# Kernel tuning notes

Measured on AMD Instinct MI355X. Metric: run time of the kernel, lower is better.

The kernel has to match this reference:

```python
"""One hybrid post-norm decoder layer (Hymba-style parallel head groups).

Mixer sublayer: one combined input projection D_MODEL -> [S5 channels | MoBA q | k | v].
  Head group A: S5 diagonal complex SSM (32 channel groups x 16 channels, each driving a
    64-dim complex diagonal state, ZOH, associative scan), Re(C.state)+D*u, then GELU+GLU.
  Head group B: MoBA block-sparse causal attention (8 heads x 64, NoPE, blocks of 256,
    top-3 fully-past blocks chosen by q.mean(k) plus own causal block, gathered).
  Outputs are concatenated over head groups into one output projection.
Channel sublayer: PEER product-key retrieval over 128^2 single-neuron experts.
Residual: DeepNorm post-norm, x <- LayerNorm(alpha*x + sublayer(x)).

Input  x: (BATCH, SEQ, D_MODEL) float32.  Output: (BATCH, SEQ, D_MODEL).
"""
import math
import jax, jax.numpy as jnp
from jax import lax

D_MODEL = 1024
BATCH = 4
SEQ = 8192
DEPTH = 1

D_SSM = 512
SSM_GROUP = 16
N_SSM_GROUPS = D_SSM // SSM_GROUP
SSM_STATE = 64
N_ATT_HEADS = 8
ATT_HEAD_DIM = 64
D_ATT = N_ATT_HEADS * ATT_HEAD_DIM
D_MIX = D_SSM + D_ATT
D_IN_PROJ = D_SSM + 3 * D_ATT
MOBA_BLOCK = 256
MOBA_TOPK = 3
Q_CHUNK = 32
PEER_HEADS = 8
PEER_KEY_DIM = 256
PEER_HALF = PEER_KEY_DIM // 2
PEER_N_KEYS = 128
PEER_N_EXPERTS = PEER_N_KEYS * PEER_N_KEYS
PEER_TOPK = 16
TOKEN_CHUNK = 128
LN_EPS = 1e-5
DN_ALPHA = (2.0 * DEPTH) ** 0.25
DN_BETA = (8.0 * DEPTH) ** -0.25
NEG = -1e30


def _layernorm(x, g, b):
    xf = x.astype(jnp.float32)
    mu = jnp.mean(xf, axis=-1, keepdims=True)
    var = jnp.mean(jnp.square(xf - mu), axis=-1, keepdims=True)
    y = (xf - mu) * lax.rsqrt(var + LN_EPS) * g.astype(jnp.float32) + b.astype(jnp.float32)
    return y.astype(x.dtype)


def _diag_op(e1, e2):
    a1, b1 = e1
    a2, b2 = e2
    return a1 * a2, a2 * b1 + b2


def _s5(u, a_re, a_im, log_dt, b_re, b_im, c_re, c_im, d_skip, w_glu):
    bsz, L, _ = u.shape
    uf = u.astype(jnp.float32).reshape(bsz, L, N_SSM_GROUPS, SSM_GROUP)
    lam = lax.complex(a_re.astype(jnp.float32), a_im.astype(jnp.float32))
    dt = jnp.exp(log_dt.astype(jnp.float32))[:, None]
    lam_bar = jnp.exp(lam * dt)
    b_c = lax.complex(b_re.astype(jnp.float32), b_im.astype(jnp.float32))
    b_bar = ((lam_bar - 1.0) / lam)[:, :, None] * b_c
    bu = jnp.einsum('blgh,gph->blgp', uf.astype(jnp.complex64), b_bar)
    a = jnp.broadcast_to(lam_bar, (1, L) + lam_bar.shape)
    _, states = lax.associative_scan(_diag_op, (a, bu), axis=1)
    c_c = lax.complex(c_re.astype(jnp.float32), c_im.astype(jnp.float32))
    y = jnp.real(jnp.einsum('blgp,ghp->blgh', states, c_c)) + d_skip.astype(jnp.float32) * uf
    y = jax.nn.gelu(y.reshape(bsz, L, D_SSM))
    y = y * jax.nn.sigmoid(y @ w_glu.astype(jnp.float32))
    return y.astype(u.dtype)


def _moba(q, k, v):
    bsz, L, _ = q.shape
    n_blk = -(-L // MOBA_BLOCK)
    lp = n_blk * MOBA_BLOCK
    pad = lp - L

    def heads(t):
        t = jnp.pad(t, ((0, 0), (0, pad), (0, 0)))
        return t.reshape(bsz, lp, N_ATT_HEADS, ATT_HEAD_DIM).transpose(0, 2, 1, 3)

    qh, kh, vh = heads(q), heads(k), heads(v)
    kb = kh.reshape(bsz, N_ATT_HEADS, n_blk, MOBA_BLOCK, ATT_HEAD_DIM)
    vb = vh.reshape(bsz, N_ATT_HEADS, n_blk, MOBA_BLOCK, ATT_HEAD_DIM)
    kmean = jnp.mean(kb.astype(jnp.float32), axis=3)
    n_sel = min(MOBA_TOPK, n_blk)
    n_chunks = lp // Q_CHUNK
    qc = qh.reshape(bsz, N_ATT_HEADS, n_chunks, Q_CHUNK, ATT_HEAD_DIM).transpose(2, 0, 1, 3, 4)
    bi = jnp.arange(bsz)[:, None, None, None]
    hi = jnp.arange(N_ATT_HEADS)[None, :, None, None]
    blk_ids = jnp.arange(n_blk)
    scale = ATT_HEAD_DIM ** -0.5

    def chunk(args):
        c, qq = args
        start = c * Q_CHUNK
        own = start // MOBA_BLOCK
        q_pos = start + jnp.arange(Q_CHUNK)
        qf = qq.astype(jnp.float32)
        gate = jnp.einsum('bhqd,bhnd->bhqn', qf, kmean)
        gate = jnp.where(blk_ids < own, gate, NEG)
        _, sel = lax.top_k(gate, n_sel)
        valid = sel < own
        ks = kb[bi, hi, sel].astype(jnp.float32)
        vs = vb[bi, hi, sel].astype(jnp.float32)
        s_sel = jnp.einsum('bhqd,bhqskd->bhqsk', qf, ks) * scale
        s_sel = jnp.where(valid[..., None], s_sel, NEG)
        s_sel = s_sel.reshape(bsz, N_ATT_HEADS, Q_CHUNK, n_sel * MOBA_BLOCK)
        ko = lax.dynamic_index_in_dim(kb, own, axis=2, keepdims=False).astype(jnp.float32)
        vo = lax.dynamic_index_in_dim(vb, own, axis=2, keepdims=False).astype(jnp.float32)
        k_pos = own * MOBA_BLOCK + jnp.arange(MOBA_BLOCK)
        s_own = jnp.einsum('bhqd,bhkd->bhqk', qf, ko) * scale
        s_own = jnp.where(k_pos[None, :] <= q_pos[:, None], s_own, NEG)
        p = jax.nn.softmax(jnp.concatenate([s_sel, s_own], axis=-1), axis=-1)
        p_sel = p[..., :n_sel * MOBA_BLOCK].reshape(bsz, N_ATT_HEADS, Q_CHUNK, n_sel, MOBA_BLOCK)
        p_own = p[..., n_sel * MOBA_BLOCK:]
        o = jnp.einsum('bhqsk,bhqskd->bhqd', p_sel, vs) + jnp.einsum('bhqk,bhkd->bhqd', p_own, vo)
        return o.astype(qq.dtype)

    out = lax.map(chunk, (jnp.arange(n_chunks), qc))
    out = out.transpose(1, 2, 0, 3, 4).reshape(bsz, N_ATT_HEADS, lp, ATT_HEAD_DIM)[:, :, :L]
    return out.transpose(0, 2, 1, 3).reshape(bsz, L, D_ATT)


def _hybrid_mixer(h, w_in, a_re, a_im, log_dt, b_re, b_im, c_re, c_im, d_skip, w_glu, w_out):
    proj = h @ w_in
    u = proj[..., :D_SSM]
    q = proj[..., D_SSM:D_SSM + D_ATT]
    k = proj[..., D_SSM + D_ATT:D_SSM + 2 * D_ATT]
    v = proj[..., D_SSM + 2 * D_ATT:]
    y_ssm = _s5(u, a_re, a_im, log_dt, b_re, b_im, c_re, c_im, d_skip, w_glu)
    y_att = _moba(q, k, v)
    return jnp.concatenate([y_ssm, y_att], axis=-1) @ w_out


def _peer(h, w_q, sub_keys, expert_u, expert_v):
    bsz, L, d = h.shape
    n_tok = bsz * L
    xt = h.reshape(n_tok // TOKEN_CHUNK, TOKEN_CHUNK, d)

    def chunk(xc):
        q = (xc @ w_q).astype(jnp.float32).reshape(TOKEN_CHUNK, PEER_HEADS, 2, PEER_HALF)
        s = jnp.einsum('thcd,hcnd->thcn', q, sub_keys.astype(jnp.float32))
        s1, i1 = lax.top_k(s[:, :, 0], PEER_TOPK)
        s2, i2 = lax.top_k(s[:, :, 1], PEER_TOPK)
        cand = (s1[..., :, None] + s2[..., None, :]).reshape(TOKEN_CHUNK, PEER_HEADS, PEER_TOPK * PEER_TOPK)
        cidx = (i1[..., :, None] * PEER_N_KEYS + i2[..., None, :]).reshape(TOKEN_CHUNK, PEER_HEADS, PEER_TOPK * PEER_TOPK)
        top, pos = lax.top_k(cand, PEER_TOPK)
        eidx = jnp.take_along_axis(cidx, pos, axis=-1)
        g = jax.nn.softmax(top, axis=-1)
        u = expert_u[eidx].astype(jnp.float32)
        act = jax.nn.gelu(jnp.einsum('td,thkd->thk', xc.astype(jnp.float32), u))
        out = jnp.einsum('thk,thkd->td', g * act, expert_v[eidx].astype(jnp.float32))
        return out.astype(xc.dtype)

    return lax.map(chunk, xt).reshape(bsz, L, d)


def setup_inputs(seed: int = 0) -> dict:
    key = jax.random.key(seed)
    ks = jax.random.split(key, 20)
    f32 = jnp.float32
    G, P, H = N_SSM_GROUPS, SSM_STATE, SSM_GROUP
    x = jax.random.normal(ks[0], (BATCH, SEQ, D_MODEL), f32)
    w_in = jax.random.normal(ks[1], (DEPTH, D_MODEL, D_IN_PROJ), f32) * D_MODEL ** -0.5
    ssm_a_re = -0.5 + 0.01 * jax.random.normal(ks[2], (DEPTH, G, P), f32)
    ssm_a_im = jnp.pi * jnp.arange(P, dtype=f32)[None, None, :] + 0.01 * jax.random.normal(ks[3], (DEPTH, G, P), f32)
    ssm_log_dt = jax.random.uniform(ks[4], (DEPTH, G), f32, math.log(1e-3), math.log(1e-1))
    ssm_b_re = jax.random.normal(ks[5], (DEPTH, G, P, H), f32) * (2.0 * H) ** -0.5
    ssm_b_im = jax.random.normal(ks[6], (DEPTH, G, P, H), f32) * (2.0 * H) ** -0.5
    ssm_c_re = jax.random.normal(ks[7], (DEPTH, G, H, P), f32) * (2.0 * P) ** -0.5
    ssm_c_im = jax.random.normal(ks[8], (DEPTH, G, H, P), f32) * (2.0 * P) ** -0.5
    ssm_d = jax.random.normal(ks[9], (DEPTH, G, H), f32)
    ssm_w_glu = jax.random.normal(ks[10], (DEPTH, D_SSM, D_SSM), f32) * D_SSM ** -0.5
    w_out = jax.random.normal(ks[11], (DEPTH, D_MIX, D_MODEL), f32) * (D_MIX ** -0.5) * DN_BETA
    ln1_g = 1.0 + 0.02 * jax.random.normal(ks[12], (DEPTH, D_MODEL), f32)
    ln1_b = 0.02 * jax.random.normal(ks[13], (DEPTH, D_MODEL), f32)
    peer_w_q = jax.random.normal(ks[14], (DEPTH, D_MODEL, PEER_HEADS * PEER_KEY_DIM), f32) * D_MODEL ** -0.5
    peer_sub_keys = jax.random.normal(ks[15], (DEPTH, PEER_HEADS, 2, PEER_N_KEYS, PEER_HALF), f32) * PEER_HALF ** -0.5
    peer_u = jax.random.normal(ks[16], (DEPTH, PEER_N_EXPERTS, D_MODEL), f32) * D_MODEL ** -0.5
    peer_v = jax.random.normal(ks[17], (DEPTH, PEER_N_EXPERTS, D_MODEL), f32) * DN_BETA * PEER_HEADS ** -0.5
    ln2_g = 1.0 + 0.02 * jax.random.normal(ks[18], (DEPTH, D_MODEL), f32)
    ln2_b = 0.02 * jax.random.normal(ks[19], (DEPTH, D_MODEL), f32)
    return {"x": x, "w_in": w_in, "ssm_a_re": ssm_a_re, "ssm_a_im": ssm_a_im,
            "ssm_log_dt": ssm_log_dt, "ssm_b_re": ssm_b_re, "ssm_b_im": ssm_b_im,
            "ssm_c_re": ssm_c_re, "ssm_c_im": ssm_c_im, "ssm_d": ssm_d,
            "ssm_w_glu": ssm_w_glu, "w_out": w_out, "ln1_g": ln1_g, "ln1_b": ln1_b,
            "peer_w_q": peer_w_q, "peer_sub_keys": peer_sub_keys, "peer_u": peer_u,
            "peer_v": peer_v, "ln2_g": ln2_g, "ln2_b": ln2_b}


def reference(x, w_in, ssm_a_re, ssm_a_im, ssm_log_dt, ssm_b_re, ssm_b_im, ssm_c_re, ssm_c_im,
              ssm_d, ssm_w_glu, w_out, ln1_g, ln1_b, peer_w_q, peer_sub_keys, peer_u, peer_v,
              ln2_g, ln2_b):
    h = x
    for l in range(DEPTH):
        mix = _hybrid_mixer(h, w_in[l], ssm_a_re[l], ssm_a_im[l], ssm_log_dt[l], ssm_b_re[l],
                            ssm_b_im[l], ssm_c_re[l], ssm_c_im[l], ssm_d[l], ssm_w_glu[l], w_out[l])
        h = _layernorm(DN_ALPHA * h + mix, ln1_g[l], ln1_b[l])
        ffn = _peer(h, peer_w_q[l], peer_sub_keys[l], peer_u[l], peer_v[l])
        h = _layernorm(DN_ALPHA * h + ffn, ln2_g[l], ln2_b[l])
    return h
```

## Files before the change

### kernel.hip

```cpp
#include <hip/hip_runtime.h>
#include <hip/hip_cooperative_groups.h>
#include <cstdio>
#include <cstdint>
namespace cg = cooperative_groups;

#ifndef PROBE_DUP
#define PROBE_DUP -1
#endif
#define DI __device__ __forceinline__
#define RBLK ((int)blockIdx.x)
#define RGRID ((int)gridDim.x)
#define RTID ((int)threadIdx.x)
#define VHALF (RTID >> 8)
#define VT (RTID & 255)
#define VB (RBLK * 2 + VHALF)
#define NVB (RGRID * 2)
constexpr int VLDS = 70912;

typedef unsigned short u16;
using bf16x8 = __attribute__((ext_vector_type(8))) short;
using f32x4  = __attribute__((ext_vector_type(4))) float;
using f32x16 = __attribute__((ext_vector_type(16))) float;
typedef _Float16 h2 __attribute__((ext_vector_type(2)));
typedef _Float16 h8 __attribute__((ext_vector_type(8)));

constexpr int NTOK = 32768, DM = 1024, SEQ = 8192;
constexpr float ALPHA = 1.189207115002721f;
constexpr size_t MB = 1u << 20;
constexpr size_t OFF_QB = 0, OFF_KB = 32 * MB, OFF_UH = 0, OFF_VH = 32 * MB;
constexpr size_t OFF_UQ = 0, OFF_VQ = 16 * MB, OFF_US = 32 * MB, OFF_VS = 33 * MB;
constexpr size_t OFF_XQ = 400 * MB, OFF_SX = 432 * MB, OFF_W2 = 434 * MB, OFF_E2 = 450 * MB, OFF_ZP = 160 * MB;
constexpr size_t OFF_XB = 64 * MB, OFF_YB = 64 * MB, OFF_H1H = 64 * MB;
constexpr size_t OFF_OPART = 128 * MB, OFF_LSE = 256 * MB, OFF_Z1 = 128 * MB, OFF_QP = 128 * MB, OFF_EIDX = 128 * MB, OFF_G = 144 * MB;
constexpr size_t OFF_WY = 260 * MB, OFF_WST = 332 * MB, OFF_SLOC = 340 * MB, OFF_LIST = 348 * MB;
constexpr size_t OFF_H1B = 256 * MB, OFF_ST = 256 * MB;
constexpr size_t OFF_WINT = 384 * MB, OFF_WQT = 388 * MB, OFF_WOT = 392 * MB, OFF_WGT = 394 * MB, OFF_SKB = 394 * MB + 512 * 1024;
constexpr size_t OFF_KTAB = 395 * MB, OFF_KMEAN = 397 * MB, OFF_GCOUNT = 397 * MB + 256 * 1024;
constexpr size_t OFF_VT = 400 * MB, OFF_CAT = 400 * MB, OFF_UG = 464 * MB;
constexpr size_t WS_NEED = 500 * MB;
constexpr size_t OFF_BAR = 398 * MB;
constexpr int UGLD = 1152;
constexpr int LDS_BYTES = 2 * 70912 + 16;

struct Params {
  const float *x, *w_in, *a_re, *a_im, *log_dt, *b_re, *b_im, *c_re, *c_im, *dsk, *w_glu, *w_out, *ln1g, *ln1b, *w_q, *subk, *pu, *pv, *ln2g, *ln2b;
  float* out;
  char* ws;
};

typedef __bf16 bf2_t __attribute__((ext_vector_type(2)));
typedef float f2_t __attribute__((ext_vector_type(2)));
DI unsigned pack2bf(float a, float b) { const f2_t v = {a, b}; return __builtin_bit_cast(unsigned, __builtin_convertvector(v, bf2_t)); }
DI u16 f2bf(float x) { return (u16)(pack2bf(x, 0.f) & 0xffffu); }
DI float bf2f(u16 b) { return __uint_as_float(((unsigned)b) << 16); }
DI float gelu_t(float x) { float u = 0.7978845608028654f * (x + 0.044715f * x * x * x); float e = __expf(2.f * u); float t = 1.f - 2.f / (1.f + e); return 0.5f * x * (1.f + t); }
DI float2 cmul(float2 a, float2 b) { return make_float2(a.x * b.x - a.y * b.y, a.x * b.y + a.y * b.x); }
DI float2 cexpf2(float re, float im) { float e = expf(re); float s, c; sincosf(im, &s, &c); return make_float2(e * c, e * s); }
DI float dpp_row_sum_f0(float v) {
  v += __int_as_float(__builtin_amdgcn_update_dpp(0, __float_as_int(v), 0xB1, 0xF, 0xF, true));
  v += __int_as_float(__builtin_amdgcn_update_dpp(0, __float_as_int(v), 0x4E, 0xF, 0xF, true));
  v += __int_as_float(__builtin_amdgcn_update_dpp(0, __float_as_int(v), 0x141, 0xF, 0xF, true));
  v += __int_as_float(__builtin_amdgcn_update_dpp(0, __float_as_int(v), 0x140, 0xF, 0xF, true));
  return v;
}
DI float rl_f(float v, int l) { return __int_as_float(__builtin_amdgcn_readlane(__float_as_int(v), l)); }
DI float wave_sum(float v) { v = dpp_row_sum_f0(v); return (rl_f(v, 0) + rl_f(v, 16)) + (rl_f(v, 32) + rl_f(v, 48)); }
DI float wave_max(float v) {
  v = fmaxf(v, __int_as_float(__builtin_amdgcn_update_dpp(0, __float_as_int(v), 0xB1, 0xF, 0xF, true)));
  v = fmaxf(v, __int_as_float(__builtin_amdgcn_update_dpp(0, __float_as_int(v), 0x4E, 0xF, 0xF, true)));
  v = fmaxf(v, __int_as_float(__builtin_amdgcn_update_dpp(0, __float_as_int(v), 0x141, 0xF, 0xF, true)));
  v = fmaxf(v, __int_as_float(__builtin_amdgcn_update_dpp(0, __float_as_int(v), 0x140, 0xF, 0xF, true)));
  return fmaxf(fmaxf(rl_f(v, 0), rl_f(v, 16)), fmaxf(rl_f(v, 32), rl_f(v, 48)));
}

template <bool SWAP, class Epi>
DI void gemm_tile(const u16* __restrict__ Ag, long lda, const u16* __restrict__ Bg, long ldb, int ka0, int ka1, int kb0, int kb1, char* shm, Epi&& epi) {
  const int tid = VT, wid = tid >> 6, lane = tid & 63, wr = wid >> 1, wc = wid & 1, fr = lane & 15, fq = lane >> 4;
  const int na = ka1 - ka0, nk = na + (kb1 - kb0);
  f32x4 acc[4][4];
#pragma unroll
  for (int m = 0; m < 4; ++m)
#pragma unroll
    for (int n = 0; n < 4; ++n) acc[m][n] = f32x4{0.f, 0.f, 0.f, 0.f};
  auto stage = [&](int buf, int kt) {
    char* SA = shm + buf * 32768; char* SB = SA + 16384;
#pragma unroll
    for (int i = 0; i < 4; ++i) {
      const int q = i * 256 + tid, r = q >> 3, c16 = (q & 7) ^ ((r >> 1) & 7);
      __builtin_amdgcn_global_load_lds((const unsigned*)(Ag + (long)r * lda + kt * 64 + c16 * 8), (__attribute__((address_space(3))) unsigned*)(SA + q * 16), 16, 0, 0);
      __builtin_amdgcn_global_load_lds((const unsigned*)(Bg + (long)r * ldb + kt * 64 + c16 * 8), (__attribute__((address_space(3))) unsigned*)(SB + q * 16), 16, 0, 0);
    }
  };
  stage(0, ka0 < ka1 ? ka0 : kb0);
  for (int i = 0; i < nk; ++i) {
    asm volatile("s_waitcnt vmcnt(0)" ::: "memory");
    __syncthreads();
    if (i + 1 < nk) { const int j = i + 1; stage(j & 1, j < na ? ka0 + j : kb0 + (j - na)); }
    const char* SA = shm + (i & 1) * 32768; const char* SB = SA + 16384;
#pragma unroll
    for (int ks = 0; ks < 2; ++ks) {
      bf16x8 At[4], Bt[4];
#pragma unroll
      for (int m = 0; m < 4; ++m) {
        const int ra = wr * 64 + m * 16 + fr, rb = wc * 64 + m * 16 + fr;
        At[m] = *reinterpret_cast<const bf16x8*>(SA + ra * 128 + (((ks * 4 + fq) ^ ((ra >> 1) & 7)) * 16));
        Bt[m] = *reinterpret_cast<const bf16x8*>(SB + rb * 128 + (((ks * 4 + fq) ^ ((rb >> 1) & 7)) * 16));
      }
#pragma unroll
      for (int m = 0; m < 4; ++m)
#pragma unroll
        for (int n = 0; n < 4; ++n) acc[m][n] = SWAP ? __builtin_amdgcn_mfma_f32_16x16x32_bf16(Bt[n], At[m], acc[m][n], 0, 0, 0) : __builtin_amdgcn_mfma_f32_16x16x32_bf16(At[m], Bt[n], acc[m][n], 0, 0, 0);
    }
  }
  __syncthreads();
#pragma unroll
  for (int m = 0; m < 4; ++m)
#pragma unroll
    for (int n = 0; n < 4; ++n) { if (SWAP) epi(wr * 64 + m * 16 + fr, wc * 64 + n * 16 + fq * 4, acc[m][n]); else epi(wr * 64 + m * 16 + fq * 4, wc * 64 + n * 16 + fr, acc[m][n]); }
}

template <class Epi>
DI void gemm_tile256(const u16* __restrict__ Ag, long lda, const u16* __restrict__ Bg, long ldb, int nk, char* shm, Epi&& epi) {
  const int tid = RTID, wid = tid >> 6, lane = tid & 63, wr = wid >> 2, wc = wid & 3, fr = lane & 15, fq = lane >> 4;
  f32x4 acc[8][4];
#pragma unroll
  for (int m = 0; m < 8; ++m)
#pragma unroll
    for (int n = 0; n < 4; ++n) acc[m][n] = f32x4{0.f, 0.f, 0.f, 0.f};
  const int q0 = tid, q1 = 512 + tid;
  const int r0 = q0 >> 2, r1 = q1 >> 2, c0 = (q0 & 3) ^ ((r0 >> 2) & 3), c1 = (q1 & 3) ^ ((r1 >> 2) & 3);
  const u16* a0 = Ag + (long)r0 * lda + c0 * 8; const u16* a1 = Ag + (long)r1 * lda + c1 * 8;
  const u16* b0 = Bg + (long)r0 * ldb + c0 * 8; const u16* b1 = Bg + (long)r1 * ldb + c1 * 8;
  auto stage = [&](int j) {
    char* SA = shm + (j & 3) * 32768; char* SB = SA + 16384;
    __builtin_amdgcn_global_load_lds((const unsigned*)(a0 + j * 32), (__attribute__((address_space(3))) unsigned*)(SA + q0 * 16), 16, 0, 0);
    __builtin_amdgcn_global_load_lds((const unsigned*)(a1 + j * 32), (__attribute__((address_space(3))) unsigned*)(SA + q1 * 16), 16, 0, 0);
    __builtin_amdgcn_global_load_lds((const unsigned*)(b0 + j * 32), (__attribute__((address_space(3))) unsigned*)(SB + q0 * 16), 16, 0, 0);
    __builtin_amdgcn_global_load_lds((const unsigned*)(b1 + j * 32), (__attribute__((address_space(3))) unsigned*)(SB + q1 * 16), 16, 0, 0);
  };
  __syncthreads();
  stage(0);
  if (nk > 1) stage(1);
  if (nk > 2) stage(2);
  for (int i = 0; i < nk; ++i) {
    if (i + 2 < nk) asm volatile("s_waitcnt vmcnt(8)" ::: "memory");
    else if (i + 1 < nk) asm volatile("s_waitcnt vmcnt(4)" ::: "memory");
    else asm volatile("s_waitcnt vmcnt(0)" ::: "memory");
    __builtin_amdgcn_s_barrier();
    __builtin_amdgcn_sched_barrier(0);
    const char* SA = shm + (i & 3) * 32768; const char* SB = SA + 16384;
    bf16x8 At[8], Bt[4];
#pragma unroll
    for (int n = 0; n < 4; ++n) { const int rb = wc * 64 + n * 16 + fr; Bt[n] = *reinterpret_cast<const bf16x8*>(SB + rb * 64 + ((fq ^ ((rb >> 2) & 3)) * 16)); }
#pragma unroll
    for (int m = 0; m < 8; ++m) { const int ra = wr * 128 + m * 16 + fr; At[m] = *reinterpret_cast<const bf16x8*>(SA + ra * 64 + ((fq ^ ((ra >> 2) & 3)) * 16)); }
    if (i + 3 < nk) stage(i + 3);
#pragma unroll
    for (int m = 0; m < 8; ++m)
#pragma unroll
      for (int n = 0; n < 4; ++n) acc[m][n] = __builtin_amdgcn_mfma_f32_16x16x32_bf16(Bt[n], At[m], acc[m][n], 0, 0, 0);
  }
  __syncthreads();
#pragma unroll
  for (int m = 0; m < 8; ++m)
#pragma unroll
    for (int n = 0; n < 4; ++n) epi(wr * 128 + m * 16 + fr, wc * 64 + n * 16 + fq * 4, acc[m][n]);
}

DI int xcd_tile(int q, int x, int C) { if (C >= 8) { const int cpx = C >> 3; return (q / cpx) * C + x * cpx + q % cpx; } const int rpx = 8 / C; return (q * rpx + x / C) * C + (x % C); }
#define TILE_LOOP(tile, N, C)                                                                                          \
  for (int q0_ = (RBLK >> 3) * 2, tile = 0;                                                                            \
       q0_ < (N) / 8 && ((tile = xcd_tile((q0_ + VHALF < (N) / 8 ? q0_ + VHALF : q0_), RBLK & 7, (C))), true);          \
       q0_ += (RGRID >> 3) * 2)

DI void transpose_bf16(const float* __restrict__ src, int K, int N, u16* __restrict__ dst) {
  const long total = (long)(K / 8) * N;
  for (long idx = (long)VB * 256 + VT; idx < total; idx += (long)NVB * 256) {
    int n = (int)(idx % N), k8 = (int)(idx / N);
    unsigned w[4];
#pragma unroll
    for (int j = 0; j < 4; ++j) w[j] = pack2bf(src[(long)(k8 * 8 + 2 * j) * N + n], src[(long)(k8 * 8 + 2 * j + 1) * N + n]);
    *reinterpret_cast<uint4*>(dst + (long)n * K + k8 * 8) = make_uint4(w[0], w[1], w[2], w[3]);
  }
}
DI void cvt_bf16(const float* __restrict__ src, long n, u16* __restrict__ dst) {
  for (long idx = (long)VB * 256 + VT; idx < n / 8; idx += (long)NVB * 256) {
    float4 a = reinterpret_cast<const float4*>(src)[idx * 2], b = reinterpret_cast<const float4*>(src)[idx * 2 + 1];
    reinterpret_cast<uint4*>(dst)[idx] = make_uint4(pack2bf(a.x, a.y), pack2bf(a.z, a.w), pack2bf(b.x, b.y), pack2bf(b.z, b.w));
  }
}
DI void cvt_f16(const float* __restrict__ src, long n, _Float16* __restrict__ dst) {
  for (long idx = (long)VB * 256 + VT; idx < n / 8; idx += (long)NVB * 256) {
    float4 a = reinterpret_cast<const float4*>(src)[idx * 2], b = reinterpret_cast<const float4*>(src)[idx * 2 + 1];
    h8 o; o[0] = (_Float16)a.x; o[1] = (_Float16)a.y; o[2] = (_Float16)a.z; o[3] = (_Float16)a.w; o[4] = (_Float16)b.x; o[5] = (_Float16)b.y; o[6] = (_Float16)b.z; o[7] = (_Float16)b.w;
    reinterpret_cast<h8*>(dst)[idx] = o;
  }
}
DI float2 ssm_f(const Params& P, int g, int p, float dt) {
  float ar = P.a_re[g * 64 + p], ai = P.a_im[g * 64 + p];
  float2 lb = cexpf2(ar * dt, ai * dt);
  float nr = lb.x - 1.f, ni = lb.y, den = ar * ar + ai * ai;
  return make_float2((nr * ar + ni * ai) / den, (ni * ar - nr * ai) / den);
}

DI void phase0(const Params& P, char* smem) {
  char* ws = P.ws;
  cvt_bf16(P.x, (long)NTOK * DM, (u16*)(ws + OFF_XB));
  transpose_bf16(P.w_in, 1024, 2048, (u16*)(ws + OFF_WINT));
  transpose_bf16(P.w_glu, 512, 512, (u16*)(ws + OFF_WGT));
  transpose_bf16(P.w_out, 1024, 1024, (u16*)(ws + OFF_WOT));
  transpose_bf16(P.w_q, 1024, 2048, (u16*)(ws + OFF_WQT));
  cvt_bf16(P.subk, 8 * 2 * 128 * 128, (u16*)(ws + OFF_SKB));
  const long gtid = (long)VB * 256 + VT, gstride = (long)NVB * 256;
  {
    u16* Wst = (u16*)(ws + OFF_WST);
    for (long idx = gtid; idx < 32L * 64 * 64; idx += gstride) {
      const int g = (int)(idx >> 12), p = (int)(idx >> 6) & 63, j = (int)idx & 63;
      const float dt = expf(P.log_dt[g]);
      const float ar = P.a_re[g * 64 + p], ai = P.a_im[g * 64 + p];
      const float d = (float)(63 - j);
      const float2 E = cmul(cexpf2(ar * dt * d, ai * dt * d), ssm_f(P, g, p, dt));
      unsigned wr_[8], wi_[8];
#pragma unroll
      for (int q = 0; q < 8; ++q) {
        const float2 v0 = cmul(E, make_float2(P.b_re[(g * 64 + p) * 16 + 2 * q], P.b_im[(g * 64 + p) * 16 + 2 * q]));
        const float2 v1 = cmul(E, make_float2(P.b_re[(g * 64 + p) * 16 + 2 * q + 1], P.b_im[(g * 64 + p) * 16 + 2 * q + 1]));
        wr_[q] = pack2bf(v0.x, v1.x); wi_[q] = pack2bf(v0.y, v1.y);
      }
      uint4* dr = reinterpret_cast<uint4*>(Wst + ((long)g * 128 + 2 * p) * 1024 + j * 16);
      uint4* di = reinterpret_cast<uint4*>(Wst + ((long)g * 128 + 2 * p + 1) * 1024 + j * 16);
      dr[0] = make_uint4(wr_[0], wr_[1], wr_[2], wr_[3]); dr[1] = make_uint4(wr_[4], wr_[5], wr_[6], wr_[7]);
      di[0] = make_uint4(wi_[0], wi_[1], wi_[2], wi_[3]); di[1] = make_uint4(wi_[4], wi_[5], wi_[6], wi_[7]);
    }
  }
  {
    u16* Wy = (u16*)(ws + OFF_WY);
    for (long idx = gtid; idx < 32L * 64 * 64; idx += gstride) {
      const int g = (int)(idx >> 12), i = (int)(idx >> 6) & 63, p = (int)idx & 63;
      const float dt = expf(P.log_dt[g]);
      const float ar = P.a_re[g * 64 + p], ai = P.a_im[g * 64 + p];
      const float d = (float)(i + 1);
      const float2 E = cexpf2(ar * dt * d, ai * dt * d);
#pragma unroll
      for (int h = 0; h < 16; ++h) {
        const float2 z = cmul(make_float2(P.c_re[(g * 16 + h) * 64 + p], P.c_im[(g * 16 + h) * 64 + p]), E);
        *reinterpret_cast<unsigned*>(Wy + ((long)g * 1024 + i * 16 + h) * UGLD + 1024 + 2 * p) = pack2bf(z.x, -z.y);
      }
    }
  }
  {
    float* Ktab = (float*)(ws + OFF_KTAB);
    float2* Es = (float2*)smem;
    for (int item0 = RBLK * 2; item0 < 32 * 64; item0 += RGRID * 2) {
      const int item = item0 + VHALF;
      int g = item >> 6, d = item & 63, tid = VT;
      if (tid < 64) {
        float dt = expf(P.log_dt[g]);
        float ar = P.a_re[g * 64 + tid], ai = P.a_im[g * 64 + tid];
        Es[tid] = cmul(cexpf2(ar * dt * (float)d, ai * dt * (float)d), ssm_f(P, g, tid, dt));
      }
      __syncthreads();
      int h = tid >> 4, hp = tid & 15;
      float s = 0.f;
      for (int p = 0; p < 64; ++p) {
        float2 T = cmul(Es[p], make_float2(P.b_re[(g * 64 + p) * 16 + hp], P.b_im[(g * 64 + p) * 16 + hp]));
        s += P.c_re[(g * 16 + h) * 64 + p] * T.x - P.c_im[(g * 16 + h) * 64 + p] * T.y;
      }
      Ktab[((g * 64 + d) * 16 + h) * 16 + hp] = s;
      __syncthreads();
    }
  }
  {
    int* gcount = (int*)(ws + OFF_GCOUNT);
    for (long idx = gtid; idx < 1024; idx += gstride) gcount[idx] = 0;
  }
}

DI void phase1(const Params& P, char* smem) {
  char* ws = P.ws;
  const u16* xb = (const u16*)(ws + OFF_XB);
  const u16* WinT = (const u16*)(ws + OFF_WINT);
  u16* UG = (u16*)(ws + OFF_UG); u16* Qb = (u16*)(ws + OFF_QB); u16* Kb = (u16*)(ws + OFF_KB); u16* Vt = (u16*)(ws + OFF_VT);
  for (int q = RBLK >> 3; q < 128; q += RGRID >> 3) {
    const int brow = q * 256, bcol = (RBLK & 7) * 256;
    gemm_tile256(xb + (long)brow * 1024, 1024, WinT + (long)bcol * 1024, 1024, 32, smem, [&](int row, int col0, f32x4 v) {
      const int r = brow + row, c = bcol + col0;
      const uint2 pk = make_uint2(pack2bf(v[0], v[1]), pack2bf(v[2], v[3]));
      if (bcol < 512) {
        const int g = c >> 4, hp = c & 15, m = r >> 6, j = r & 63;
        *reinterpret_cast<uint2*>(UG + ((long)g * 512 + m) * UGLD + j * 16 + hp) = pk;
      } else if (bcol < 1024) {
        *reinterpret_cast<uint2*>(Qb + (long)r * 512 + (c - 512)) = pk;
      } else if (bcol < 1536) {
        *reinterpret_cast<uint2*>(Kb + (long)r * 512 + (c - 1024)) = pk;
      } else {
        const int hd = c - 1536, b = r >> 13, l = r & 8191;
#pragma unroll
        for (int j = 0; j < 4; ++j) Vt[((long)(b * 512 + hd + j)) * 8192 + l] = f2bf(v[j]);
      }
    });
  }
  {
    const float* Ktab = (const float*)(ws + OFF_KTAB);
    u16* Wy = (u16*)(ws + OFF_WY);
    for (long idx = (long)VB * 256 + VT; idx < 32L * 1024 * 128; idx += (long)NVB * 256) {
      int g = (int)(idx >> 17), n = (int)(idx >> 7) & 1023, k8 = (int)idx & 127, i = n >> 4, h = n & 15, j = k8 >> 1, hp0 = (k8 & 1) * 8;
      if (k8 * 8 >= ((n >> 7) + 1) * 128) continue;
      uint4 o = make_uint4(0, 0, 0, 0);
      if (j <= i) {
        const float4* kp = reinterpret_cast<const float4*>(Ktab + ((g * 64 + (i - j)) * 16 + h) * 16 + hp0);
        float4 a = kp[0], b = kp[1];
        o = make_uint4(pack2bf(a.x, a.y), pack2bf(a.z, a.w), pack2bf(b.x, b.y), pack2bf(b.z, b.w));
      }
      *reinterpret_cast<uint4*>(Wy + ((long)g * 1024 + n) * UGLD + k8 * 8) = o;
    }
  }
}

DI void phase2(const Params& P, char* smem) {
  char* ws = P.ws;
  const u16* UG = (const u16*)(ws + OFF_UG); const u16* Wst = (const u16*)(ws + OFF_WST);
  float* Sloc = (float*)(ws + OFF_SLOC);
  for (int tile0 = RBLK * 2; tile0 < 32 * 4; tile0 += RGRID * 2) {
    const int tile = tile0 + VHALF;
    const int g = tile >> 2, brow = (tile & 3) * 128;
    gemm_tile<true>(UG + ((long)g * 512 + brow) * UGLD, UGLD, Wst + (long)g * 128 * 1024, 1024, 0, 16, 0, 0, smem, [&](int row, int col0, f32x4 v) {
      *reinterpret_cast<float4*>(Sloc + ((long)g * 512 + brow + row) * 128 + col0) = make_float4(v[0], v[1], v[2], v[3]);
    });
  }
  const u16* Kb = (const u16*)(ws + OFF_KB);
  float* kmean = (float*)(ws + OFF_KMEAN);
  float* red = (float*)smem;
  for (int item0 = RBLK * 2; item0 < 1024; item0 += RGRID * 2) {
    const int item = item0 + VHALF;
    const int bh = item >> 5, n = item & 31, b = bh >> 3, h = bh & 7, tid = VT, d = tid & 63, part = tid >> 6;
    float s = 0.f;
    for (int kk = 0; kk < 64; ++kk) s += bf2f(Kb[((long)(b * 8192 + n * 256 + part * 64 + kk)) * 512 + h * 64 + d]);
    red[tid] = s;
    __syncthreads();
    if (tid < 64) kmean[(bh * 32 + n) * 64 + tid] = (red[tid] + red[tid + 64] + red[tid + 128] + red[tid + 192]) * (1.f / 256.f);
    __syncthreads();
  }
}

DI void phase3(const Params& P, char* smem) {
  char* ws = P.ws;
  {
    u16* UG = (u16*)(ws + OFF_UG); const float* Sloc = (const float*)(ws + OFF_SLOC);
    for (int id = VB * 256 + VT; id < 8192; id += NVB * 256) {
      const int p = id & 63, b = (id >> 6) & 3, g = id >> 8;
      const float dt = expf(P.log_dt[g]);
      const float ar = P.a_re[g * 64 + p], ai = P.a_im[g * 64 + p];
      const float2 lamT = cexpf2(ar * dt * 64.f, ai * dt * 64.f);
      float2 s = make_float2(0.f, 0.f);
      for (int c0 = 0; c0 < 128; c0 += 16) {
        const long m0 = (long)g * 512 + b * 128 + c0;
        float2 loc[16];
#pragma unroll
        for (int k = 0; k < 16; ++k) loc[k] = *reinterpret_cast<const float2*>(Sloc + (m0 + k) * 128 + 2 * p);
#pragma unroll
        for (int k = 0; k < 16; ++k) {
          *reinterpret_cast<unsigned*>(UG + (m0 + k) * UGLD + 1024 + 2 * p) = pack2bf(s.x, s.y);
          s = cmul(lamT, s); s.x += loc[k].x; s.y += loc[k].y;
        }
      }
    }
  }
  {
    const u16* Qb = (const u16*)(ws + OFF_QB);
    const float* kmean = (const float*)(ws + OFF_KMEAN);
    int* gcount = (int*)(ws + OFF_GCOUNT);
    u16* list = (u16*)(ws + OFF_LIST);
    float* km = (float*)smem;
    int* cnt = (int*)(smem + 31 * 64 * 4);
    int* base = cnt + 32;
    for (int item0 = RBLK * 2; item0 < 1024; item0 += RGRID * 2) {
      const int item = item0 + VHALF;
      const int bh = item >> 5, own = (item & 512) ? 31 - (item & 31) : (item & 31), b = bh >> 3, h = bh & 7, tid = VT;
      const bool act = own > 0;
      if (act) for (int i = tid; i < own * 64; i += 256) km[i] = kmean[bh * 32 * 64 + i];
      if (tid < 32) cnt[tid] = 0;
      __syncthreads();
      const int l = own * 256 + tid;
      float v0 = -3e38f, v1 = -3e38f, v2 = -3e38f; int n0 = 0, n1 = 0, n2 = 0;
      if (act) {
        const u16* qrow = Qb + ((long)(b * 8192 + l)) * 512 + h * 64;
        float q[64];
#pragma unroll
        for (int c8 = 0; c8 < 8; ++c8) {
          uint4 w = *reinterpret_cast<const uint4*>(qrow + c8 * 8);
          q[c8 * 8 + 0] = __uint_as_float(w.x << 16); q[c8 * 8 + 1] = __uint_as_float(w.x & 0xffff0000u);
          q[c8 * 8 + 2] = __uint_as_float(w.y << 16); q[c8 * 8 + 3] = __uint_as_float(w.y & 0xffff0000u);
          q[c8 * 8 + 4] = __uint_as_float(w.z << 16); q[c8 * 8 + 5] = __uint_as_float(w.z & 0xffff0000u);
          q[c8 * 8 + 6] = __uint_as_float(w.w << 16); q[c8 * 8 + 7] = __uint_as_float(w.w & 0xffff0000u);
        }
        for (int n = 0; n < own; ++n) {
          float sacc = 0.f;
#pragma unroll
          for (int d = 0; d < 64; ++d) sacc += q[d] * km[n * 64 + d];
          if (sacc > v2) {
            if (sacc > v1) { v2 = v1; n2 = n1; if (sacc > v0) { v1 = v0; n1 = n0; v0 = sacc; n0 = n; } else { v1 = sacc; n1 = n; } }
            else { v2 = sacc; n2 = n; }
          }
        }
      }
      const int nsel = own < 3 ? own : 3;
      int p0 = 0, p1 = 0, p2 = 0;
      if (nsel > 0) p0 = atomicAdd(&cnt[n0], 1);
      if (nsel > 1) p1 = atomicAdd(&cnt[n1], 1);
      if (nsel > 2) p2 = atomicAdd(&cnt[n2], 1);
      __syncthreads();
      if (tid < 32) base[tid] = cnt[tid] > 0 ? atomicAdd(&gcount[bh * 32 + tid], cnt[tid]) : 0;
      __syncthreads();
      if (nsel > 0) list[((long)(bh * 32 + n0)) * 8192 + base[n0] + p0] = (u16)((l << 2) | 0);
      if (nsel > 1) list[((long)(bh * 32 + n1)) * 8192 + base[n1] + p1] = (u16)((l << 2) | 1);
      if (nsel > 2) list[((long)(bh * 32 + n2)) * 8192 + base[n2] + p2] = (u16)((l << 2) | 2);
      __syncthreads();
    }
  }
}

DI float xor32_max(float v) { const auto r = __builtin_amdgcn_permlane32_swap(__float_as_uint(v), __float_as_uint(v), false, false); return fmaxf(__uint_as_float(r[0]), __uint_as_float(r[1])); }
DI float xor32_sum(float v) { const auto r = __builtin_amdgcn_permlane32_swap(__float_as_uint(v), __float_as_uint(v), false, false); return __uint_as_float(r[0]) + __uint_as_float(r[1]); }
DI int crow(int i, int hh) { return (i & 3) + 8 * (i >> 2) + 4 * hh; }

DI void attn_task(const Params& P, int bh, int n, int t, int lane, const char* Ks, const char* Vs) {
  char* ws = P.ws;
  const u16* Qb = (const u16*)(ws + OFF_QB);
  const int* gcount = (const int*)(ws + OFF_GCOUNT); const u16* list = (const u16*)(ws + OFF_LIST);
  u16* Opart = (u16*)(ws + OFF_OPART); float* Lse = (float*)(ws + OFF_LSE);
  const int b = bh >> 3, h = bh & 7, r = lane & 31, hh = lane >> 5;
  const bool own = t < 8;
  int lq, slot; bool valid = true;
  if (own) { lq = n * 256 + t * 32 + r; slot = 3; }
  else {
    const int cnt = gcount[bh * 32 + n], idx = (t - 8) * 32 + r;
    valid = idx < cnt;
    const int e = list[((long)(bh * 32 + n)) * 8192 + (valid ? idx : 0)];
    lq = e >> 2; slot = e & 3;
  }
  bf16x8 qf[4];
  {
    const u16* qrow = Qb + ((long)(b * 8192 + lq)) * 512 + h * 64 + 8 * hh;
#pragma unroll
    for (int s = 0; s < 4; ++s) qf[s] = *reinterpret_cast<const bf16x8*>(qrow + 16 * s);
  }
  float m_run = -1e30f, l_run = 0.f;
  f32x16 O0, O1;
#pragma unroll
  for (int i = 0; i < 16; ++i) { O0[i] = 0.f; O1[i] = 0.f; }
  const int nkt = own ? (t + 1) : 8;
  for (int kt = 0; kt < nkt; ++kt) {
    const int kbase = n * 256 + kt * 32;
    const int krow = kt * 32 + r;
    f32x16 S;
#pragma unroll
    for (int i = 0; i < 16; ++i) S[i] = 0.f;
#pragma unroll
    for (int s = 0; s < 4; ++s) {
      const bf16x8 kf = *reinterpret_cast<const bf16x8*>(Ks + krow * 128 + (((2 * s + hh) ^ ((krow >> 1) & 7)) * 16));
      S = __builtin_amdgcn_mfma_f32_32x32x16_bf16(kf, qf[s], S, 0, 0, 0);
    }
    const bool diag = own && (kt == t);
    constexpr float SC2 = 0.125f * 1.4426950408889634f;
    float mx = -1e30f;
#pragma unroll
    for (int i = 0; i < 16; ++i) {
      if (diag && (kbase + crow(i, hh) > lq)) S[i] = -1e30f;
      mx = fmaxf(mx, S[i]);
    }
    mx = xor32_max(mx);
    const float m_new = fmaxf(m_run, mx * SC2);
    const float alpha = __builtin_amdgcn_exp2f(m_run - m_new);
    float rs = 0.f;
#pragma unroll
    for (int i = 0; i < 16; ++i) { float pv = __builtin_amdgcn_exp2f(fmaf(S[i], SC2, -m_new)); S[i] = pv; rs += pv; }
    rs = xor32_sum(rs);
    l_run = l_run * alpha + rs; m_run = m_new;
    if (__ballot(alpha != 1.f)) {
#pragma unroll
      for (int i = 0; i < 16; ++i) { O0[i] *= alpha; O1[i] *= alpha; }
    }
#pragma unroll
    for (int s = 0; s < 2; ++s) {
      const uint4 ppk = make_uint4(pack2bf(S[8 * s], S[8 * s + 1]), pack2bf(S[8 * s + 2], S[8 * s + 3]), pack2bf(S[8 * s + 4], S[8 * s + 5]), pack2bf(S[8 * s + 6], S[8 * s + 7]));
      const bf16x8 pf = __builtin_bit_cast(bf16x8, ppk);
#pragma unroll
      for (int dt = 0; dt < 2; ++dt) {
        const char* vp = Vs + (dt * 32 + r) * 528 + (kt * 32 + 16 * s + 4 * hh) * 2;
        const uint2 lo = *reinterpret_cast<const uint2*>(vp), hi = *reinterpret_cast<const uint2*>(vp + 16);
        const uint4 vv = make_uint4(lo.x, lo.y, hi.x, hi.y);
        if (dt == 0) O0 = __builtin_amdgcn_mfma_f32_32x32x16_bf16(__builtin_bit_cast(bf16x8, vv), pf, O0, 0, 0, 0);
        else O1 = __builtin_amdgcn_mfma_f32_32x32x16_bf16(__builtin_bit_cast(bf16x8, vv), pf, O1, 0, 0, 0);
      }
    }
  }
  if (valid) {
    const float inv = 1.f / l_run;
    const long rowid = ((long)(b * 8192 + lq) * 8 + h) * 4 + slot;
    u16* op = Opart + rowid * 64;
#pragma unroll
    for (int gq = 0; gq < 4; ++gq) {
      *reinterpret_cast<uint2*>(op + 8 * gq + 4 * hh) = make_uint2(pack2bf(O0[4 * gq] * inv, O0[4 * gq + 1] * inv), pack2bf(O0[4 * gq + 2] * inv, O0[4 * gq + 3] * inv));
      *reinterpret_cast<uint2*>(op + 32 + 8 * gq + 4 * hh) = make_uint2(pack2bf(O1[4 * gq] * inv, O1[4 * gq + 1] * inv), pack2bf(O1[4 * gq + 2] * inv, O1[4 * gq + 3] * inv));
    }
    if (hh == 0) Lse[rowid] = (m_run + __log2f(l_run)) * 0.6931471805599453f;
  }
}

DI void phase4(const Params& P, char* smem) {
  char* ws = P.ws;
  const u16* UG = (const u16*)(ws + OFF_UG); const u16* Wy = (const u16*)(ws + OFF_WY);
  u16* Yb = (u16*)(ws + OFF_YB);
  TILE_LOOP(tile, 32 * 4 * 8, 8) {
    const int trow = tile >> 3, g = (trow >> 5) * 8 + (tile & 7), brow = (trow & 3) * 128, cidx = (trow >> 2) & 7, bcol = ((trow & 64) ? 7 - cidx : cidx) * 128;
    gemm_tile<true>(UG + ((long)g * 512 + brow) * UGLD, UGLD, Wy + ((long)g * 1024 + bcol) * UGLD, UGLD, 0, (bcol + 128) / 64, 16, 18, smem, [&](int row, int col0, f32x4 v) {
      const int n = bcol + col0, i = n >> 4, h = n & 15, m = brow + row;
      const float4 dsk = *reinterpret_cast<const float4*>(P.dsk + g * 16 + h);
      const uint2 uu = *reinterpret_cast<const uint2*>(UG + ((long)g * 512 + m) * UGLD + n);
      const float y0 = gelu_t(v[0] + dsk.x * __uint_as_float(uu.x << 16)), y1 = gelu_t(v[1] + dsk.y * __uint_as_float(uu.x & 0xffff0000u));
      const float y2 = gelu_t(v[2] + dsk.z * __uint_as_float(uu.y << 16)), y3 = gelu_t(v[3] + dsk.w * __uint_as_float(uu.y & 0xffff0000u));
      *reinterpret_cast<uint2*>(Yb + ((long)m * 64 + i) * 512 + g * 16 + h) = make_uint2(pack2bf(y0, y1), pack2bf(y2, y3));
    });
  }
  const int wid = VT >> 6, lane = VT & 63, tid = VT;
  const int* gcount = (const int*)(ws + OFF_GCOUNT);
  const u16* Kb = (const u16*)(ws + OFF_KB); const u16* Vt = (const u16*)(ws + OFF_VT);
  char* Ks = smem; char* Vs = smem + 32768;
  int* pre = (int*)(smem + 32768 + 33792);
  int* part = pre + 1032;
  __syncthreads();
  {
    if (tid < 32) { int s = 0; for (int k = 0; k < 32; ++k) s += (4 + ((gcount[tid * 32 + k] + 31) >> 5) + 7) >> 3; part[tid + 1] = s; }
    __syncthreads();
    if (tid == 0) { part[0] = 0; for (int k = 1; k <= 32; ++k) part[k] += part[k - 1]; }
    __syncthreads();
    if (tid < 32) { int s = part[tid]; for (int k = 0; k < 32; ++k) { pre[tid * 32 + k] = s; s += (4 + ((gcount[tid * 32 + k] + 31) >> 5) + 7) >> 3; } }
    if (tid == 0) pre[1024] = part[32];
    __syncthreads();
  }
  const int total = pre[1024];
  const int per = (total + 7) >> 3, slot = (RBLK >> 3) * 2 + VHALF, nslot = (RGRID >> 3) * 2;
  for (int k0 = 0; k0 < per; k0 += nslot) {
    const int kk = k0 + slot, it_ = (RBLK & 7) * per + kk;
    const bool act = kk < per && it_ < total;
    const int it = act ? it_ : 0;
    int lo = 0, hi = 1024;
    while (hi - lo > 1) { const int mid = (lo + hi) >> 1; if (pre[mid] <= it) lo = mid; else hi = mid; }
    const int bh = lo >> 5, n = lo & 31, b = bh >> 3, h = bh & 7;
    const int ntask = 4 + ((gcount[lo] + 31) >> 5);
    const int task = (it - pre[lo]) * 8 + wid;
    uint4 kr[8], vr[8];
#pragma unroll
    for (int i = 0; i < 8; ++i) {
      const int q = i * 256 + tid;
      kr[i] = *reinterpret_cast<const uint4*>(Kb + ((long)(b * 8192 + n * 256 + (q >> 3))) * 512 + h * 64 + (q & 7) * 8);
      vr[i] = *reinterpret_cast<const uint4*>(Vt + ((long)(bh * 64 + (q >> 5))) * 8192 + n * 256 + (q & 31) * 8);
    }
#pragma unroll
    for (int i = 0; i < 8; ++i) {
      const int q = i * 256 + tid, row = q >> 3;
      *reinterpret_cast<uint4*>(Ks + row * 128 + (((q & 7) ^ ((row >> 1) & 7)) * 16)) = kr[i];
      *reinterpret_cast<uint4*>(Vs + (q >> 5) * 528 + (q & 31) * 16) = vr[i];
    }
    __syncthreads();
    if (act && task < ntask) {
      if (task < 4) { attn_task(P, bh, n, task, lane, Ks, Vs); attn_task(P, bh, n, 7 - task, lane, Ks, Vs); }
      else attn_task(P, bh, n, task - 4 + 8, lane, Ks, Vs);
    }
    if (act && task + 4 < ntask) attn_task(P, bh, n, task + 4 - 4 + 8, lane, Ks, Vs);
    __syncthreads();
  }
}

DI void phase5(const Params& P, char* smem) {
  char* ws = P.ws;
  const u16* Yb = (const u16*)(ws + OFF_YB); const u16* WgT = (const u16*)(ws + OFF_WGT);
  u16* cat = (u16*)(ws + OFF_CAT);
  TILE_LOOP(tile, 256 * 4, 4) {
    const int brow = (tile >> 2) * 128, bcol = (tile & 3) * 128;
    gemm_tile<true>(Yb + (long)brow * 512, 512, WgT + (long)bcol * 512, 512, 0, 8, 0, 0, smem, [&](int row, int col0, f32x4 v) {
      const long r = brow + row; const int c = bcol + col0;
      const uint2 yy = *reinterpret_cast<const uint2*>(Yb + r * 512 + c);
      const float o0 = __uint_as_float(yy.x << 16) / (1.f + __expf(-v[0])), o1 = __uint_as_float(yy.x & 0xffff0000u) / (1.f + __expf(-v[1]));
      const float o2 = __uint_as_float(yy.y << 16) / (1.f + __expf(-v[2])), o3 = __uint_as_float(yy.y & 0xffff0000u) / (1.f + __expf(-v[3]));
      *reinterpret_cast<uint2*>(cat + r * 1024 + c) = make_uint2(pack2bf(o0, o1), pack2bf(o2, o3));
    });
  }
  const u16* Opart = (const u16*)(ws + OFF_OPART); const float* Lse = (const float*)(ws + OFF_LSE);
  for (long idx = (long)VB * 256 + VT; idx < (long)NTOK * 64; idx += (long)NVB * 256) {
    const int dg = (int)idx & 7, h = (int)(idx >> 3) & 7; const long tok = idx >> 6;
    const int l = (int)(tok & 8191); const int ownb = l >> 8; const int nv = ownb < 3 ? ownb : 3;
    const long base = (tok * 8 + h) * 4;
    float ls[4]; float mx = -3e38f;
#pragma unroll
    for (int s = 0; s < 4; ++s) { const bool ok = (s == 3) || (s < nv); ls[s] = ok ? Lse[base + s] : -3e38f; mx = fmaxf(mx, ls[s]); }
    float acc[8]; float wsum = 0.f;
#pragma unroll
    for (int k = 0; k < 8; ++k) acc[k] = 0.f;
#pragma unroll
    for (int s = 0; s < 4; ++s) {
      const bool ok = (s == 3) || (s < nv);
      if (ok) {
        const float w = __expf(ls[s] - mx); wsum += w;
        uint4 o = *reinterpret_cast<const uint4*>(Opart + (base + s) * 64 + dg * 8);
        acc[0] += w * __uint_as_float(o.x << 16); acc[1] += w * __uint_as_float(o.x & 0xffff0000u);
        acc[2] += w * __uint_as_float(o.y << 16); acc[3] += w * __uint_as_float(o.y & 0xffff0000u);
        acc[4] += w * __uint_as_float(o.z << 16); acc[5] += w * __uint_as_float(o.z & 0xffff0000u);
        acc[6] += w * __uint_as_float(o.w << 16); acc[7] += w * __uint_as_float(o.w & 0xffff0000u);
      }
    }
    const float inv = 1.f / wsum;
    *reinterpret_cast<uint4*>(cat + tok * 1024 + 512 + h * 64 + dg * 8) =
        make_uint4(pack2bf(acc[0] * inv, acc[1] * inv), pack2bf(acc[2] * inv, acc[3] * inv), pack2bf(acc[4] * inv, acc[5] * inv), pack2bf(acc[6] * inv, acc[7] * inv));
  }
}

DI void phase6(const Params& P, char* smem) {
  char* ws = P.ws;
  const u16* cat = (const u16*)(ws + OFF_CAT); const u16* WoT = (const u16*)(ws + OFF_WOT);
  float* Z1 = (float*)(ws + OFF_Z1);
  for (int q = RBLK >> 3; q < 64; q += RGRID >> 3) {
    const int brow = (q * 2 + ((RBLK & 7) >> 2)) * 256, bcol = (RBLK & 3) * 256;
    gemm_tile256(cat + (long)brow * 1024, 1024, WoT + (long)bcol * 1024, 1024, 32, smem, [&](int row, int col0, f32x4 v) {
      const long o = (long)(brow + row) * 1024 + bcol + col0;
      const float4 xs = *reinterpret_cast<const float4*>(P.x + o);
      *reinterpret_cast<float4*>(Z1 + o) = make_float4(ALPHA * xs.x + v[0], ALPHA * xs.y + v[1], ALPHA * xs.z + v[2], ALPHA * xs.w + v[3]);
    });
  }
}

DI void phase7(const Params& P, char* smem) {
  char* ws = P.ws;
  const float* Z1 = (const float*)(ws + OFF_Z1);
  _Float16* h1h = (_Float16*)(ws + OFF_H1H); u16* h1b = (u16*)(ws + OFF_H1B);
  const int wid = VT >> 6, lane = VT & 63;
  for (int row = VB * 4 + wid; row < NTOK; row += NVB * 4) {
    float4 z[4]; float s = 0.f;
#pragma unroll
    for (int k = 0; k < 4; ++k) { z[k] = *reinterpret_cast<const float4*>(Z1 + (long)row * 1024 + k * 256 + lane * 4); s += z[k].x + z[k].y + z[k].z + z[k].w; }
    const float mu = wave_sum(s) * (1.f / 1024.f);
    float q = 0.f;
#pragma unroll
    for (int k = 0; k < 4; ++k) { float a = z[k].x - mu, b = z[k].y - mu, c = z[k].z - mu, d = z[k].w - mu; q += a * a + b * b + c * c + d * d; }
    const float rstd = rsqrtf(wave_sum(q) * (1.f / 1024.f) + 1e-5f);
#pragma unroll
    for (int k = 0; k < 4; ++k) {
      const int c0 = k * 256 + lane * 4;
      const float4 gg = *reinterpret_cast<const float4*>(P.ln1g + c0), bb = *reinterpret_cast<const float4*>(P.ln1b + c0);
      const float y0 = (z[k].x - mu) * rstd * gg.x + bb.x, y1 = (z[k].y - mu) * rstd * gg.y + bb.y, y2 = (z[k].z - mu) * rstd * gg.z + bb.z, y3 = (z[k].w - mu) * rstd * gg.w + bb.w;
      typedef _Float16 h4 __attribute__((ext_vector_type(4)));
      h4 hv; hv[0] = (_Float16)y0; hv[1] = (_Float16)y1; hv[2] = (_Float16)y2; hv[3] = (_Float16)y3;
      *reinterpret_cast<h4*>(h1h + (long)row * 1024 + c0) = hv;
      *reinterpret_cast<uint2*>(h1b + (long)row * 1024 + c0) = make_uint2(pack2bf(y0, y1), pack2bf(y2, y3));
      z[k] = make_float4(y0, y1, y2, y3);
    }
    float am = 0.f;
#pragma unroll
    for (int k = 0; k < 4; ++k) am = fmaxf(am, fmaxf(fmaxf(fabsf(z[k].x), fabsf(z[k].y)), fmaxf(fabsf(z[k].z), fabsf(z[k].w))));
    am = wave_max(am);
    const float xinv = am > 0.f ? 127.f / am : 0.f;
#pragma unroll
    for (int k = 0; k < 4; ++k) {
      const unsigned pk = ((unsigned)((int)rintf(z[k].x * xinv) & 0xff)) | ((unsigned)((int)rintf(z[k].y * xinv) & 0xff) << 8) |
                          ((unsigned)((int)rintf(z[k].z * xinv) & 0xff) << 16) | ((unsigned)((int)rintf(z[k].w * xinv) & 0xff) << 24);
      *reinterpret_cast<unsigned*>(ws + OFF_XQ + (long)row * 1024 + k * 256 + lane * 4) = pk;
    }
    if (lane == 0) reinterpret_cast<float*>(ws + OFF_SX)[row] = am * (1.f / 127.f);
  }
  for (int row = VB * 4 + wid; row < 2 * 16384; row += NVB * 4) {
    const bool isv = row >= 16384; const int e = row & 16383;
    const float* src = (isv ? P.pv : P.pu) + (long)e * 1024 + lane * 16;
    float f[16];
#pragma unroll
    for (int k = 0; k < 4; ++k) { const float4 a = reinterpret_cast<const float4*>(src)[k]; f[4 * k] = a.x; f[4 * k + 1] = a.y; f[4 * k + 2] = a.z; f[4 * k + 3] = a.w; }
    float am = 0.f;
#pragma unroll
    for (int k = 0; k < 16; ++k) am = fmaxf(am, fabsf(f[k]));
    am = wave_max(am);
    const float inv = am > 0.f ? 127.f / am : 0.f;
    unsigned w[4];
#pragma unroll
    for (int k = 0; k < 4; ++k) {
      unsigned pk = 0;
#pragma unroll
      for (int b = 0; b < 4; ++b) { int q = (int)rintf(f[4 * k + b] * inv); q = q > 127 ? 127 : (q < -127 ? -127 : q); pk |= ((unsigned)((isv ? q + 128 : q) & 0xff)) << (8 * b); }
      w[k] = pk;
    }
    *reinterpret_cast<uint4*>(ws + (isv ? OFF_VQ + ((long)(lane >> 3) * 16384 + e) * 128 + (lane & 7) * 16 : OFF_UQ + (long)e * 1024 + lane * 16)) = make_uint4(w[0], w[1], w[2], w[3]);
    if (lane == 0) reinterpret_cast<float*>(ws + (isv ? OFF_VS : OFF_US))[e] = am * (1.f / 127.f);
  }
}

DI void phase8(const Params& P, char* smem) {
  char* ws = P.ws;
  const u16* h1b = (const u16*)(ws + OFF_H1B); const u16* WqT = (const u16*)(ws + OFF_WQT);
  u16* Qp = (u16*)(ws + OFF_QP);
  for (int q = RBLK >> 3; q < 128; q += RGRID >> 3) {
    const int brow = q * 256, bcol = (RBLK & 7) * 256;
    gemm_tile256(h1b + (long)brow * 1024, 1024, WqT + (long)bcol * 1024, 1024, 32, smem, [&](int row, int col0, f32x4 v) {
      *reinterpret_cast<uint2*>(Qp + (long)(brow + row) * 2048 + bcol + col0) = make_uint2(pack2bf(v[0], v[1]), pack2bf(v[2], v[3]));
    });
  }
}

DI void phase9(const Params& P, char* smem) {
  char* ws = P.ws;
  const u16* Qp = (const u16*)(ws + OFF_QP); const u16* SKb = (const u16*)(ws + OFF_SKB);
  _Float16* ST = (_Float16*)(ws + OFF_ST);
  TILE_LOOP(tile, 256 * 16, 16) {
    const int brow = (tile >> 4) * 128, hc = tile & 15;
    gemm_tile<false>(Qp + (long)brow * 2048 + hc * 128, 2048, SKb + (long)hc * 128 * 128, 128, 0, 2, 0, 0, smem, [&](int row0, int col, f32x4 v) {
      typedef _Float16 h4 __attribute__((ext_vector_type(4)));
      h4 hv; hv[0] = (_Float16)v[0]; hv[1] = (_Float16)v[1]; hv[2] = (_Float16)v[2]; hv[3] = (_Float16)v[3];
      *reinterpret_cast<h4*>(ST + ((long)(hc * 128 + col)) * NTOK + brow + row0) = hv;
    });
  }
}

DI unsigned umax_(unsigned a, unsigned b) { return a > b ? a : b; }
// ... 473 lines not shown
```

Baseline: 2.028 ms.

## Defer weight conversions and Wy build into later phases on idle blocks

Moves the bf16 transposes of w_glu, w_out, w_q and the sub-key conversion out of phase0 and into the end of phase2. There they run only on blocks with index 64 and up, which are otherwise idle once the small phase2 loops finish. The Wy matrix build moves from the end of phase1 into phase3 and runs on blocks 16 and up, next to the top-k selection work. The aim is to take non-critical prep work off the early phases and hide it in load-imbalanced phases. The risk is extra work on blocks that were already busy, and it relies on the consumers of these buffers running only after the grid syncs that follow.

```diff
diff --git a/kernel.hip b/kernel.hip
--- a/kernel.hip
+++ b/kernel.hip
@@ -173,9 +173,9 @@
        q0_ < (N) / 8 && ((tile = xcd_tile((q0_ + VHALF < (N) / 8 ? q0_ + VHALF : q0_), RBLK & 7, (C))), true);          \
        q0_ += (RGRID >> 3) * 2)
 
-DI void transpose_bf16(const float* __restrict__ src, int K, int N, u16* __restrict__ dst) {
+DI void transpose_bf16(const float* __restrict__ src, int K, int N, u16* __restrict__ dst, int vb, int nvb) {
   const long total = (long)(K / 8) * N;
-  for (long idx = (long)VB * 256 + VT; idx < total; idx += (long)NVB * 256) {
+  for (long idx = (long)vb * 256 + VT; idx < total; idx += (long)nvb * 256) {
     int n = (int)(idx % N), k8 = (int)(idx / N);
     unsigned w[4];
 #pragma unroll
@@ -183,8 +183,8 @@
     *reinterpret_cast<uint4*>(dst + (long)n * K + k8 * 8) = make_uint4(w[0], w[1], w[2], w[3]);
   }
 }
-DI void cvt_bf16(const float* __restrict__ src, long n, u16* __restrict__ dst) {
-  for (long idx = (long)VB * 256 + VT; idx < n / 8; idx += (long)NVB * 256) {
+DI void cvt_bf16(const float* __restrict__ src, long n, u16* __restrict__ dst, int vb, int nvb) {
+  for (long idx = (long)vb * 256 + VT; idx < n / 8; idx += (long)nvb * 256) {
     float4 a = reinterpret_cast<const float4*>(src)[idx * 2], b = reinterpret_cast<const float4*>(src)[idx * 2 + 1];
     reinterpret_cast<uint4*>(dst)[idx] = make_uint4(pack2bf(a.x, a.y), pack2bf(a.z, a.w), pack2bf(b.x, b.y), pack2bf(b.z, b.w));
   }
@@ -205,12 +205,8 @@
 
 DI void phase0(const Params& P, char* smem) {
   char* ws = P.ws;
-  cvt_bf16(P.x, (long)NTOK * DM, (u16*)(ws + OFF_XB));
-  transpose_bf16(P.w_in, 1024, 2048, (u16*)(ws + OFF_WINT));
-  transpose_bf16(P.w_glu, 512, 512, (u16*)(ws + OFF_WGT));
-  transpose_bf16(P.w_out, 1024, 1024, (u16*)(ws + OFF_WOT));
-  transpose_bf16(P.w_q, 1024, 2048, (u16*)(ws + OFF_WQT));
-  cvt_bf16(P.subk, 8 * 2 * 128 * 128, (u16*)(ws + OFF_SKB));
+  cvt_bf16(P.x, (long)NTOK * DM, (u16*)(ws + OFF_XB), VB, NVB);
+  transpose_bf16(P.w_in, 1024, 2048, (u16*)(ws + OFF_WINT), VB, NVB);
   const long gtid = (long)VB * 256 + VT, gstride = (long)NVB * 256;
   {
     u16* Wst = (u16*)(ws + OFF_WST);
@@ -300,21 +296,6 @@
       }
     });
   }
-  {
-    const float* Ktab = (const float*)(ws + OFF_KTAB);
-    u16* Wy = (u16*)(ws + OFF_WY);
-    for (long idx = (long)VB * 256 + VT; idx < 32L * 1024 * 128; idx += (long)NVB * 256) {
-      int g = (int)(idx >> 17), n = (int)(idx >> 7) & 1023, k8 = (int)idx & 127, i = n >> 4, h = n & 15, j = k8 >> 1, hp0 = (k8 & 1) * 8;
-      if (k8 * 8 >= ((n >> 7) + 1) * 128) continue;
-      uint4 o = make_uint4(0, 0, 0, 0);
-      if (j <= i) {
-        const float4* kp = reinterpret_cast<const float4*>(Ktab + ((g * 64 + (i - j)) * 16 + h) * 16 + hp0);
-        float4 a = kp[0], b = kp[1];
-        o = make_uint4(pack2bf(a.x, a.y), pack2bf(a.z, a.w), pack2bf(b.x, b.y), pack2bf(b.z, b.w));
-      }
-      *reinterpret_cast<uint4*>(Wy + ((long)g * 1024 + n) * UGLD + k8 * 8) = o;
-    }
-  }
 }
 
 DI void phase2(const Params& P, char* smem) {
@@ -340,6 +321,16 @@
     __syncthreads();
     if (tid < 64) kmean[(bh * 32 + n) * 64 + tid] = (red[tid] + red[tid + 64] + red[tid + 128] + red[tid + 192]) * (1.f / 256.f);
     __syncthreads();
+  }
+  {
+    const bool part = RGRID > 64;
+    if (!part || RBLK >= 64) {
+      const int vb = part ? (RBLK - 64) * 2 + VHALF : VB, nvb = part ? (RGRID - 64) * 2 : NVB;
+      transpose_bf16(P.w_glu, 512, 512, (u16*)(ws + OFF_WGT), vb, nvb);
+      transpose_bf16(P.w_out, 1024, 1024, (u16*)(ws + OFF_WOT), vb, nvb);
+      transpose_bf16(P.w_q, 1024, 2048, (u16*)(ws + OFF_WQT), vb, nvb);
+      cvt_bf16(P.subk, 8 * 2 * 128 * 128, (u16*)(ws + OFF_SKB), vb, nvb);
+    }
   }
 }
 
@@ -416,6 +407,25 @@
       if (nsel > 1) list[((long)(bh * 32 + n1)) * 8192 + base[n1] + p1] = (u16)((l << 2) | 1);
       if (nsel > 2) list[((long)(bh * 32 + n2)) * 8192 + base[n2] + p2] = (u16)((l << 2) | 2);
       __syncthreads();
+    }
+  }
+  {
+    const bool part = RGRID > 16;
+    if (!part || RBLK >= 16) {
+      const int tvb = part ? (RBLK - 16) * 2 + VHALF : VB, tnvb = part ? (RGRID - 16) * 2 : NVB;
+    const float* Ktab = (const float*)(ws + OFF_KTAB);
+    u16* Wy = (u16*)(ws + OFF_WY);
+    for (long idx = (long)tvb * 256 + VT; idx < 32L * 1024 * 128; idx += (long)tnvb * 256) {
+      int g = (int)(idx >> 17), n = (int)(idx >> 7) & 1023, k8 = (int)idx & 127, i = n >> 4, h = n & 15, j = k8 >> 1, hp0 = (k8 & 1) * 8;
+      if (k8 * 8 >= ((n >> 7) + 1) * 128) continue;
+      uint4 o = make_uint4(0, 0, 0, 0);
+      if (j <= i) {
+        const float4* kp = reinterpret_cast<const float4*>(Ktab + ((g * 64 + (i - j)) * 16 + h) * 16 + hp0);
+        float4 a = kp[0], b = kp[1];
+        o = make_uint4(pack2bf(a.x, a.y), pack2bf(a.z, a.w), pack2bf(b.x, b.y), pack2bf(b.z, b.w));
+      }
+      *reinterpret_cast<uint4*>(Wy + ((long)g * 1024 + n) * UGLD + k8 * 8) = o;
+    }
     }
   }
 }
```

After: 2.010 ms. No clear change (-0.9%).
